# Optimization experiments

Measured on AMD Instinct MI355X. Metric: run time of the kernel, lower is better.

The kernel has to match this reference:

```python
import math
import jax, jax.numpy as jnp
from jax import lax

D_MODEL = 2048
BATCH = 16
SEQ = 2048
DEPTH = 1

GRID_W = 64
CTX_LEN = 256
D_SSM = 1024
GROUP_CH = 16
SSM_GROUPS = D_SSM // GROUP_CH
SSM_STATE = 64
N_DIR = 2
DT_MIN = 1e-3
DT_MAX = 1e-1
N_HEADS = 8
HEAD_DIM = 64
V_DIM = 2 * HEAD_DIM
D_QK = N_HEADS * 2 * HEAD_DIM
D_ATTN = N_HEADS * V_DIM
ATTN_SCALE = HEAD_DIM ** -0.5
ROPE_AXIS_DIM = HEAD_DIM // 2
ROPE_BASE = 10000.0
Q_BLOCK = 128
D_FF = ((8 * D_MODEL + 3 * 256 - 1) // (3 * 256)) * 256
D_IN = D_SSM + 2 * D_QK + D_ATTN + 2 * D_MODEL
IN_SPLITS = (D_SSM, D_SSM + D_QK, D_SSM + 2 * D_QK, D_SSM + 2 * D_QK + D_ATTN,
             D_SSM + 2 * D_QK + D_ATTN + D_MODEL)
EPS = 1e-6


def rms_norm(x, g):
    xf = x.astype(jnp.float32)
    y = xf * lax.rsqrt(jnp.mean(xf * xf, axis=-1, keepdims=True) + EPS)
    return (y * g.astype(jnp.float32)).astype(x.dtype)


def modulate(h, shift, scale):
    return h * (1.0 + scale) + shift


def axial_rope_tables(rows):
    row = jnp.repeat(jnp.arange(rows, dtype=jnp.float32), GRID_W)
    col = jnp.tile(jnp.arange(GRID_W, dtype=jnp.float32), rows)
    inv = 1.0 / (ROPE_BASE ** (jnp.arange(0, ROPE_AXIS_DIM, 2, dtype=jnp.float32) / ROPE_AXIS_DIM))
    ang_r = (row[:, None] * inv)[:, None, None, :]
    ang_c = (col[:, None] * inv)[:, None, None, :]
    return jnp.cos(ang_r), jnp.sin(ang_r), jnp.cos(ang_c), jnp.sin(ang_c)


def rope_half(x, cos, sin):
    x1, x2 = jnp.split(x, 2, axis=-1)
    return jnp.concatenate([x1 * cos - x2 * sin, x2 * cos + x1 * sin], axis=-1)


def apply_axial_rope(x, tables):
    cos_r, sin_r, cos_c, sin_c = tables
    xr, xc = jnp.split(x.astype(jnp.float32), 2, axis=-1)
    out = jnp.concatenate([rope_half(xr, cos_r, sin_r), rope_half(xc, cos_c, sin_c)], axis=-1)
    return out.astype(x.dtype)


def s5_discretise(a_re, a_im, log_dt, b_re, b_im):
    lam = lax.complex(a_re.astype(jnp.float32), a_im.astype(jnp.float32))
    dt = jnp.exp(log_dt.astype(jnp.float32))[:, None]
    lam_bar = jnp.exp(lam * dt)
    b = lax.complex(b_re.astype(jnp.float32), b_im.astype(jnp.float32))
    b_bar = ((lam_bar - 1.0) / lam)[..., None] * b
    return lam_bar, b_bar


def linear_scan(lam_bar, bu):
    a = jnp.broadcast_to(lam_bar, (1, bu.shape[1]) + lam_bar.shape)

    def combine(e1, e2):
        a1, b1 = e1
        a2, b2 = e2
        return a2 * a1, a2 * b1 + b2

    _, states = lax.associative_scan(combine, (a, bu), axis=1)
    return states


def s5_glu(y, w_glu, b_glu, dtype):
    z = jax.nn.gelu(y)
    return (z * jax.nn.sigmoid(z @ w_glu + b_glu)).astype(dtype)


def s5_branch(u_c, u_l, a_re, a_im, log_dt, b_re, b_im, c_re, c_im, d_skip, w_glu, b_glu, with_ctx):
    bsz, lc, _ = u_c.shape
    n_lat = u_l.shape[1]
    uc = u_c.astype(jnp.float32).reshape(bsz, lc, SSM_GROUPS, GROUP_CH)
    ul = u_l.astype(jnp.float32).reshape(bsz, n_lat, SSM_GROUPS, GROUP_CH)
    ys_c, ys_l = [], []
    for direction in range(N_DIR):
        rev = direction == 1
        lam_bar, b_bar = s5_discretise(a_re[direction], a_im[direction], log_dt[direction],
                                       b_re[direction], b_im[direction])
        c_mat = lax.complex(c_re[direction].astype(jnp.float32), c_im[direction].astype(jnp.float32))
        uc_d = jnp.flip(uc, axis=1) if rev else uc
        ul_d = jnp.flip(ul, axis=1) if rev else ul
        bu_c = jnp.einsum('blgc,gpc->blgp', uc_d.astype(jnp.complex64), b_bar)
        st_c = linear_scan(lam_bar, bu_c)
        bu_l = jnp.einsum('blgc,gpc->blgp', ul_d.astype(jnp.complex64), b_bar)
        bu_l = bu_l.at[:, 0].add(lam_bar * st_c[:, -1])
        st_l = linear_scan(lam_bar, bu_l)
        yl = jnp.real(jnp.einsum('blgp,gcp->blgc', st_l, c_mat))
        ys_l.append(jnp.flip(yl, axis=1) if rev else yl)
        if with_ctx:
            yc = jnp.real(jnp.einsum('blgp,gcp->blgc', st_c, c_mat))
            ys_c.append(jnp.flip(yc, axis=1) if rev else yc)
    d = d_skip.astype(jnp.float32).reshape(SSM_GROUPS, GROUP_CH)
    y_l = (ys_l[0] + ys_l[1] + d * ul).reshape(bsz, n_lat, D_SSM)
    y_l = s5_glu(y_l, w_glu, b_glu, u_l.dtype)
    y_c = None
    if with_ctx:
        y_c = (ys_c[0] + ys_c[1] + d * uc).reshape(bsz, lc, D_SSM)
        y_c = s5_glu(y_c, w_glu, b_glu, u_c.dtype)
    return y_c, y_l


def diff_attention(q, k, v, lam):
    s = jnp.einsum('bqhmd,bkhmd->bhmqk', q, k).astype(jnp.float32) * ATTN_SCALE
    p = jax.nn.softmax(s, axis=-1)
    p = p[:, :, 0] - lam * p[:, :, 1]
    return jnp.einsum('bhqk,bkhe->bqhe', p.astype(v.dtype), v)


def blocked_diff_attention(q, k, v, lam):
    bsz, n_lat, heads = q.shape[:3]
    nb = n_lat // Q_BLOCK
    qb = jnp.moveaxis(q.reshape(bsz, nb, Q_BLOCK, heads, 2, HEAD_DIM), 1, 0)
    ob = lax.map(lambda blk: diff_attention(blk, k, v, lam), qb)
    return jnp.moveaxis(ob, 0, 1).reshape(bsz, n_lat, heads, V_DIM)


def head_out(o, g, lam_init):
    return (rms_norm(o, g) * (1.0 - lam_init)).reshape(o.shape[0], o.shape[1], D_ATTN)


def branch_merge(y_ssm, o_attn, g_s, g_a, w_ps, w_pa, w_o):
    merged = jax.nn.sigmoid(g_s) * (y_ssm @ w_ps) + jax.nn.sigmoid(g_a) * (o_attn @ w_pa)
    return merged @ w_o


def swiglu(h, w_in, w_out):
    gate, up = jnp.split(h @ w_in, 2, axis=-1)
    return (jax.nn.silu(gate) * up) @ w_out


def setup_inputs(seed: int = 0) -> dict:
    key = jax.random.key(seed)
    ks = jax.random.split(key, 32)
    f32 = jnp.float32

    def nrm(k, shape, s):
        return jax.random.normal(k, shape, f32) * s

    ssm_shape = (DEPTH, N_DIR, SSM_GROUPS, SSM_STATE)
    return {
        "x": nrm(ks[0], (BATCH, SEQ, D_MODEL), 1.0),
        "c": nrm(ks[1], (BATCH, D_MODEL), 1.0),
        "ctx": nrm(ks[2], (BATCH, CTX_LEN, D_MODEL), 1.0),
        "c_ctx": nrm(ks[3], (D_MODEL,), 1.0),
        "w_ada": nrm(ks[4], (DEPTH, D_MODEL, 6 * D_MODEL), 0.5 * D_MODEL ** -0.5),
        "b_ada": nrm(ks[5], (DEPTH, 6 * D_MODEL), 0.02),
        "norm1_g": 1.0 + nrm(ks[6], (DEPTH, D_MODEL), 0.02),
        "w_in": nrm(ks[7], (DEPTH, D_MODEL, D_IN), D_MODEL ** -0.5),
        "ssm_a_re": -0.5 + nrm(ks[8], ssm_shape, 0.01),
        "ssm_a_im": jnp.pi * jnp.arange(SSM_STATE, dtype=f32) + nrm(ks[9], ssm_shape, 0.01),
        "ssm_log_dt": jax.random.uniform(ks[10], (DEPTH, N_DIR, SSM_GROUPS), f32,
                                         math.log(DT_MIN), math.log(DT_MAX)),
        "ssm_b_re": nrm(ks[11], ssm_shape + (GROUP_CH,), (2 * GROUP_CH) ** -0.5),
        "ssm_b_im": nrm(ks[12], ssm_shape + (GROUP_CH,), (2 * GROUP_CH) ** -0.5),
        "ssm_c_re": nrm(ks[13], (DEPTH, N_DIR, SSM_GROUPS, GROUP_CH, SSM_STATE), (2 * SSM_STATE) ** -0.5),
        "ssm_c_im": nrm(ks[14], (DEPTH, N_DIR, SSM_GROUPS, GROUP_CH, SSM_STATE), (2 * SSM_STATE) ** -0.5),
        "ssm_d": nrm(ks[15], (DEPTH, D_SSM), 1.0),
        "w_glu": nrm(ks[16], (DEPTH, D_SSM, D_SSM), D_SSM ** -0.5),
        "b_glu": nrm(ks[17], (DEPTH, D_SSM), 0.02),
        "lambda_q1": nrm(ks[18], (DEPTH, HEAD_DIM), 0.1),
        "lambda_k1": nrm(ks[19], (DEPTH, HEAD_DIM), 0.1),
        "lambda_q2": nrm(ks[20], (DEPTH, HEAD_DIM), 0.1),
        "lambda_k2": nrm(ks[21], (DEPTH, HEAD_DIM), 0.1),
        "subln_g": 1.0 + nrm(ks[22], (DEPTH, V_DIM), 0.02),
        "w_proj_ssm": nrm(ks[23], (DEPTH, D_SSM, D_MODEL), D_SSM ** -0.5),
        "w_proj_attn": nrm(ks[24], (DEPTH, D_ATTN, D_MODEL), D_ATTN ** -0.5),
        "w_out": nrm(ks[25], (DEPTH, D_MODEL, D_MODEL), D_MODEL ** -0.5),
        "norm2_g": 1.0 + nrm(ks[26], (DEPTH, D_MODEL), 0.02),
        "w_ffn_in": nrm(ks[27], (DEPTH, D_MODEL, 2 * D_FF), D_MODEL ** -0.5),
        "w_ffn_out": nrm(ks[28], (DEPTH, D_FF, D_MODEL), D_FF ** -0.5),
        "norm_f_g": 1.0 + nrm(ks[29], (D_MODEL,), 0.02),
    }


def reference(x, c, ctx, c_ctx, w_ada, b_ada, norm1_g, w_in, ssm_a_re, ssm_a_im, ssm_log_dt,
              ssm_b_re, ssm_b_im, ssm_c_re, ssm_c_im, ssm_d, w_glu, b_glu,
              lambda_q1, lambda_k1, lambda_q2, lambda_k2, subln_g,
              w_proj_ssm, w_proj_attn, w_out, norm2_g, w_ffn_in, w_ffn_out, norm_f_g):
    bsz, n_lat, _ = x.shape
    n_ctx = ctx.shape[1]
    rows = n_lat // GRID_W
    rope = axial_rope_tables(rows)
    silu_c = jax.nn.silu(c)
    silu_cc = jax.nn.silu(c_ctx)

    for li in range(DEPTH):
        with_ctx = li < DEPTH - 1
        lam_init = 0.8 - 0.6 * math.exp(-0.3 * li)
        mod = silu_c @ w_ada[li] + b_ada[li]
        mod_c = silu_cc @ w_ada[li] + b_ada[li]
        sh1, sc1, g1, sh2, sc2, g2 = jnp.split(mod[:, None, :], 6, axis=-1)
        sh1c, sc1c, g1c, sh2c, sc2c, g2c = jnp.split(mod_c, 6, axis=-1)

        h = modulate(rms_norm(x, norm1_g[li]), sh1, sc1)
        hc = modulate(rms_norm(ctx, norm1_g[li]), sh1c, sc1c)
        u, q, k, v, g_s, g_a = jnp.split(h @ w_in[li], IN_SPLITS, axis=-1)
        uc, qc, kc, vc, g_sc, g_ac = jnp.split(hc @ w_in[li], IN_SPLITS, axis=-1)

        y_ssm_c, y_ssm = s5_branch(uc, u, ssm_a_re[li], ssm_a_im[li], ssm_log_dt[li],
                                   ssm_b_re[li], ssm_b_im[li], ssm_c_re[li], ssm_c_im[li],
                                   ssm_d[li], w_glu[li], b_glu[li], with_ctx)

        lq1 = lambda_q1[li].astype(jnp.float32)
# ... rest of the reference not shown
```

## Files before the change

### kernel.hip

```cpp
#include <hip/hip_runtime.h>
#include <hip/hip_cooperative_groups.h>
#include <cstdio>
#include <cstdint>
namespace cg = cooperative_groups;

#define LAS __attribute__((address_space(3)))
#define DI __device__ __forceinline__
typedef unsigned short bf16_t;
typedef short bf16x8 __attribute__((ext_vector_type(8)));
typedef float f32x4 __attribute__((ext_vector_type(4)));
typedef float f32x16 __attribute__((ext_vector_type(16)));
typedef unsigned u32x4 __attribute__((ext_vector_type(4)));
typedef unsigned u32x2 __attribute__((ext_vector_type(2)));
typedef float f32x2_t __attribute__((ext_vector_type(2)));
typedef __bf16 bf16x2_t __attribute__((ext_vector_type(2)));

constexpr int DM = 2048, NB = 16, SEQ = 2048, LCTX = 256, MLAT = NB * SEQ, MCTX = NB * LCTX, MTOT = MLAT + MCTX;
constexpr int KVLEN = SEQ + LCTX;
constexpr int DFF = 5632, DIN = 8192, NMOD = 6 * DM;
constexpr int TCH = 32;
constexpr int UROWS_PAD = 1280, UK = 768;
constexpr float QSCALE = 0.125f * 1.4426950408889634f;
constexpr int NTHREADS = 512;
constexpr int LDS_BYTES = 147456;
// ... 80 lines not shown
        for (int b = 0; b < 2; ++b)
#pragma unroll
            for (int m = 0; m < 4; ++m)
#pragma unroll
                for (int n = 0; n < 2; ++n) acc[a][b][m][n] = (f32x4){0.f, 0.f, 0.f, 0.f};
    bf16x8 At[4][2], B0[2][2], B1[2][2];
    const char* cA = PG8_UA(cur); const char* cB = PG8_UB(cur);
    PG8_STAGE(PG8_SB(0, 0), cB, voffB); PG8_STAGE(PG8_SB(0, 1), cB + hsB, voffB); PG8_STAGE(PG8_SA(0, 0), cA, voffA); PG8_STAGE(PG8_SA(0, 1), cA + hsA, voffA);
    if (wr == 1) PG8_BAR;
    PG8_WAIT_V(2); PG8_BAR;
    PG8_STAGE(PG8_SB(1, 0), cB + kstep, voffB); PG8_STAGE(PG8_SA(1, 0), cA + kstep, voffA); PG8_STAGE(PG8_SB(1, 1), cB + hsB + kstep, voffB);
    PG8_WAIT_V(6); PG8_BAR;
    for (;;) {
        const bool has_next = S.next(ui + 1, nxt);
        const char* nA = has_next ? PG8_UA(nxt) : cA; const char* nB = has_next ? PG8_UB(nxt) : cB;
        for (int t = 0; t < nt; t += 2) {
            const bool last = (t == nt - 2);
            const char* a1 = cA + (size_t)(t + 1) * kstep;
            const char* a2 = last ? nA : cA + (size_t)(t + 2) * kstep; const char* b2 = last ? nB : cB + (size_t)(t + 2) * kstep;
            const char* a3 = a2 + kstep; const char* b3 = b2 + kstep;
            PG8_LDB(B0, 0, 0); PG8_LDB(B1, 0, 1); PG8_SCHED; PG8_LDA(At, 0, 0); PG8_STAGE(PG8_SA(1, 1), a1 + hsA, voffA);
            PG8_WAIT_V(8); PG8_WAIT_L(0); PG8_BAR; PG8_MMA(0, 0, At, B0); PG8_MMA(0, 1, At, B1); PG8_BAR; PG8_SCHED;
            PG8_LDA(At, 0, 1); PG8_STAGE(PG8_SB(0, 0), b2, voffB); PG8_STAGE(PG8_SB(0, 1), b2 + hsB, voffB); PG8_STAGE(PG8_SA(0, 0), a2, voffA);
            PG8_WAIT_V(8); PG8_WAIT_L(0); PG8_BAR; PG8_MMA(1, 0, At, B0); PG8_MMA(1, 1, At, B1); PG8_BAR; PG8_SCHED;
            PG8_LDB(B0, 1, 0); PG8_LDB(B1, 1, 1); PG8_SCHED; PG8_LDA(At, 1, 0); PG8_STAGE(PG8_SA(0, 1), a2 + hsA, voffA);
            PG8_WAIT_V(8); PG8_WAIT_L(0); PG8_BAR; PG8_MMA(0, 0, At, B0); PG8_MMA(0, 1, At, B1); PG8_BAR; PG8_SCHED;
            PG8_LDA(At, 1, 1); PG8_STAGE(PG8_SB(1, 0), b3, voffB); PG8_STAGE(PG8_SB(1, 1), b3 + hsB, voffB); PG8_STAGE(PG8_SA(1, 0), a3, voffA);
            PG8_WAIT_V(8); PG8_WAIT_L(0); PG8_BAR; PG8_MMA(1, 0, At, B0); PG8_MMA(1, 1, At, B1); PG8_BAR; PG8_SCHED;
        }
        if (wr == 0) PG8_BAR;
        E(acc, cur, wr, wc, fr, fq);
        if (!has_next) break;
#pragma unroll
        for (int a = 0; a < 2; ++a)
#pragma unroll
            for (int b = 0; b < 2; ++b)
#pragma unroll
                for (int m = 0; m < 4; ++m)
#pragma unroll
                    for (int n = 0; n < 2; ++n) acc[a][b][m][n] = (f32x4){0.f, 0.f, 0.f, 0.f};
        cur = nxt; cA = nA; cB = nB; ++ui;
        if (wr == 1) PG8_BAR;
    }
// ... 9 lines not shown
#undef PG8_WAIT_L
#undef PG8_BAR
#undef PG8_SCHED
#undef PG8_UA
#undef PG8_UB
}

#define EPI_ARGS const f32x4 (&acc)[2][2][4][2], const Unit& u, int wr, int wc, int fr, int fq
#define EPI_ROWS _Pragma("unroll") for (int ai = 0; ai < 2; ++ai) _Pragma("unroll") for (int m = 0; m < 4; ++m)
#define EPI_BJ _Pragma("unroll") for (int bj = 0; bj < 2; ++bj)
DI u32x4 pk8(const f32x4 a, const f32x4 b) { u32x4 r; r.x = pk2(a[0], a[1]); r.y = pk2(a[2], a[3]); r.z = pk2(b[0], b[1]); r.w = pk2(b[2], b[3]); return r; }
DI void unpk8(const u32x4 w, f32x4& a, f32x4& b) { a[0] = bf2f(w.x & 0xffffu); a[1] = bf2f(w.x >> 16); a[2] = bf2f(w.y & 0xffffu); a[3] = bf2f(w.y >> 16); b[0] = bf2f(w.z & 0xffffu); b[1] = bf2f(w.z >> 16); b[2] = bf2f(w.w & 0xffffu); b[3] = bf2f(w.w >> 16); }
DI f32x4 sig4(const f32x4 v) { f32x4 s; s[0] = sigmoidf_(v[0]); s[1] = sigmoidf_(v[1]); s[2] = sigmoidf_(v[2]); s[3] = sigmoidf_(v[3]); return s; }

struct EpiInProj {
    bf16_t *Ug, *Q, *Kb, *Vt, *SGs, *SGa; const float* rope;
    DI void operator()(EPI_ARGS) const {
        const int pn = u.pn; const int rbase = u.pm * 256 + wr * 64 + fr;
        EPI_ROWS {
            const int r = rbase + ai * 128 + m * 16;
            const bool lat = r < MLAT;
            int b, t; if (lat) { b = r >> 11; t = r & 2047; } else { const int rr = r - MLAT; b = rr >> 8; t = rr & 255; }
            if (pn < 4) {
                EPI_BJ { const int col = pn * 256 + bj * 128 + wc * 32 + fq * 8; const int g = col >> 4, cc = col & 15;
                    bf16_t* p = Ug + (size_t)g * (UROWS_PAD * UK) + (size_t)(r >> 5) * UK + (r & 31) * 16 + cc; *(u32x4*)p = pk8(acc[ai][bj][m][0], acc[ai][bj][m][1]); }
            } else if (pn < 12) {
                const bool isq = pn < 8;
                const int pos = (wc & 1) ? (t & 63) : (t >> 6);
                const f32x4* rp = (const f32x4*)(rope + (pos * 16 + (fq & 1) * 8) * 2);
                f32x4 cs[4];
// ... 18 lines not shown
                }
            } else if (pn < 16) {
                const int kvpos = lat ? t : SEQ + t;
                EPI_BJ { const int colv = (pn - 12) * 256 + bj * 128 + wc * 32 + fq * 8; bf16_t* p = Vt + (size_t)(b * 1024 + colv) * KVLEN + kvpos;
                    const f32x4 v0 = acc[ai][bj][m][0], v1 = acc[ai][bj][m][1];
                    p[0] = f2bf1(v0[0]); p[KVLEN] = f2bf1(v0[1]); p[2 * KVLEN] = f2bf1(v0[2]); p[3 * KVLEN] = f2bf1(v0[3]);
                    p[4 * KVLEN] = f2bf1(v1[0]); p[5 * KVLEN] = f2bf1(v1[1]); p[6 * KVLEN] = f2bf1(v1[2]); p[7 * KVLEN] = f2bf1(v1[3]); }
            } else {
                bf16_t* dst = (pn < 24 ? SGs : SGa) + (size_t)r * 2048 + (pn - (pn < 24 ? 16 : 24)) * 256;
                EPI_BJ { const int col = bj * 128 + wc * 32 + fq * 8; *(u32x4*)(dst + col) = pk8(sig4(acc[ai][bj][m][0]), sig4(acc[ai][bj][m][1])); }
            }
        }
    }
};
struct EpiSsm1 {
    float* S;
    DI void operator()(EPI_ARGS) const {
        EPI_ROWS { const int r = u.pm * 256 + wr * 64 + fr + ai * 128 + m * 16; float* rowp = S + ((size_t)u.bz * UROWS_PAD + r) * 256;
            EPI_BJ { const int col = bj * 128 + wc * 32 + fq * 8; *(f32x4*)(rowp + col) = acc[ai][bj][m][0]; *(f32x4*)(rowp + col + 4) = acc[ai][bj][m][1]; } }
    }
};
DI float gelu_tanh(float y) { const float a = 1.5957691216057308f * (y + 0.044715f * y * y * y); return y * sigmoidf_(a); }
DI f32x4 gelu4(const f32x4 v) { f32x4 z; z[0] = gelu_tanh(v[0]); z[1] = gelu_tanh(v[1]); z[2] = gelu_tanh(v[2]); z[3] = gelu_tanh(v[3]); return z; }
struct EpiSsm3 {
    bf16_t* Z;
    DI void operator()(EPI_ARGS) const {
        EPI_ROWS { const int r = u.pm * 256 + wr * 64 + fr + ai * 128 + m * 16;
            EPI_BJ { const int coln = u.pn * 256 + bj * 128 + wc * 32 + fq * 8; const int t = coln >> 4, c = coln & 15;
                *(u32x4*)(Z + (size_t)(r * TCH + t) * 1024 + u.bz * 16 + c) = pk8(gelu4(acc[ai][bj][m][0]), gelu4(acc[ai][bj][m][1])); } }
    }
};
struct EpiGlu {
    const bf16_t* Z; const float* bglu; bf16_t* Y;
    DI void operator()(EPI_ARGS) const {
        EPI_ROWS { const int r = u.pm * 256 + wr * 64 + fr + ai * 128 + m * 16;
            EPI_BJ { const int col = u.pn * 256 + bj * 128 + wc * 32 + fq * 8; const f32x4 b0 = *(const f32x4*)(bglu + col), b1 = *(const f32x4*)(bglu + col + 4);
                f32x4 z0, z1; unpk8(*(const u32x4*)(Z + (size_t)r * 1024 + col), z0, z1);
                *(u32x4*)(Y + (size_t)r * 1024 + col) = pk8(z0 * sig4(acc[ai][bj][m][0] + b0), z1 * sig4(acc[ai][bj][m][1] + b1)); } }
    }
};
struct EpiProj1 {
    const bf16_t* SG; bf16_t* tmp;
    DI void operator()(EPI_ARGS) const {
        EPI_ROWS { const int r = u.pm * 256 + wr * 64 + fr + ai * 128 + m * 16;
            EPI_BJ { const int col = u.pn * 256 + bj * 128 + wc * 32 + fq * 8; f32x4 s0, s1; unpk8(*(const u32x4*)(SG + (size_t)r * 2048 + col), s0, s1);
                *(u32x4*)(tmp + (size_t)r * 2048 + col) = pk8(s0 * acc[ai][bj][m][0], s1 * acc[ai][bj][m][1]); } }
    }
};
struct EpiProj2 {
    const bf16_t* SG; const bf16_t* tmp; bf16_t* Mg;
    DI void operator()(EPI_ARGS) const {
        EPI_ROWS { const int r = u.pm * 256 + wr * 64 + fr + ai * 128 + m * 16;
            EPI_BJ { const int col = u.pn * 256 + bj * 128 + wc * 32 + fq * 8; f32x4 s0, s1, t0, t1; unpk8(*(const u32x4*)(SG + (size_t)r * 2048 + col), s0, s1);
                unpk8(*(const u32x4*)(tmp + (size_t)r * 2048 + col), t0, t1);
                *(u32x4*)(Mg + (size_t)r * 2048 + col) = pk8(t0 + s0 * acc[ai][bj][m][0], t1 + s1 * acc[ai][bj][m][1]); } }
    }
};
struct EpiResid {
    const float* base; const float* gate; float* out;
    DI void operator()(EPI_ARGS) const {
        EPI_ROWS { const int r = u.pm * 256 + wr * 64 + fr + ai * 128 + m * 16; const float* gp = gate + (size_t)(r >> 11) * NMOD;
            EPI_BJ { const int col = u.pn * 256 + bj * 128 + wc * 32 + fq * 8; const f32x4 g0 = *(const f32x4*)(gp + col), g1 = *(const f32x4*)(gp + col + 4);
                const float* bp = base + (size_t)r * 2048 + col; const f32x4 b0 = *(const f32x4*)(bp), b1 = *(const f32x4*)(bp + 4);
                float* op = out + (size_t)r * 2048 + col; *(f32x4*)(op) = b0 + g0 * acc[ai][bj][m][0]; *(f32x4*)(op + 4) = b1 + g1 * acc[ai][bj][m][1]; } }
    }
};
struct EpiFfnIn {
    bf16_t* Hd;
    DI void operator()(EPI_ARGS) const {
        EPI_ROWS { const int r = u.pm * 256 + wr * 64 + fr + ai * 128 + m * 16;
            const int col = u.pn * 128 + wc * 32 + fq * 8;
            const f32x4 g0 = acc[ai][0][m][0], g1 = acc[ai][0][m][1];
            *(u32x4*)(Hd + (size_t)r * DFF + col) = pk8(g0 * sig4(g0) * acc[ai][1][m][0], g1 * sig4(g1) * acc[ai][1][m][1]); }
    }
};
}

namespace att {
constexpr int KROWB = 272, VROWB = 144, KT_BYTES = 64 * KROWB, VT_BYTES = 128 * VROWB, BUF = KT_BYTES + VT_BYTES, XCH_OFF = 2 * BUF;
#define MFMA32(a, b, c) __builtin_amdgcn_mfma_f32_32x32x16_bf16((a), (b), (c), 0, 0, 0)
DI void attn_phase(LAS unsigned char* lds, const bf16_t* Q, const bf16_t* Kb, const bf16_t* Vt, bf16_t* O, const float* subln, const float* lamp, int G, int cblk) {
    const int tid = threadIdx.x, lane = tid & 63, w = __builtin_amdgcn_readfirstlane(tid >> 6), q32 = lane & 31, hi = lane >> 5;
    const int map = w >> 2;
    const float lam = lamp[0];
    const int krow = (q32 & ~12) | ((q32 & 4) << 1) | ((q32 & 8) >> 1);
    const int kdst = (tid >> 4) * KROWB + (tid & 15) * 16;
    const int vdst = KT_BYTES + (tid >> 3) * VROWB + (tid & 7) * 16;
    const int kfo = krow * KROWB + (map * 64 + hi * 8) * 2;
    const int vfo = KT_BYTES + q32 * VROWB + hi * 16;
    for (int L = cblk; L < NB * 8 * 16; L += G) {
        const int bh = L >> 4, qb = L & 15, b = bh >> 3, h = bh & 7;
        const int qrow = b * SEQ + qb * 128 + (w & 3) * 32 + q32;
        bf16x8 qf[4];
        { const bf16_t* qp = Q + (size_t)qrow * 1024 + h * 128 + map * 64 + hi * 8;
#pragma unroll
          for (int ds = 0; ds < 4; ++ds) qf[ds] = *(const bf16x8*)(qp + ds * 16); }
        const bf16_t* ksrc = Kb + ((size_t)(b * KVLEN) + (tid >> 4)) * 1024 + h * 128 + (tid & 15) * 8;
        const bf16_t* vsrc = Vt + ((size_t)(bh * 128) + (tid >> 3)) * KVLEN + (tid & 7) * 8;
        u32x4 kr0, kr1, vr0, vr1;
        kr0 = *(const u32x4*)(ksrc); kr1 = *(const u32x4*)(ksrc + 32 * 1024); vr0 = *(const u32x4*)(vsrc); vr1 = *(const u32x4*)(vsrc + (size_t)64 * KVLEN);
        *(LAS u32x4*)(lds + kdst) = kr0; *(LAS u32x4*)(lds + kdst + 32 * KROWB) = kr1; *(LAS u32x4*)(lds + vdst) = vr0; *(LAS u32x4*)(lds + vdst + 64 * VROWB) = vr1;
        __syncthreads();
        f32x16 o[4];
#pragma unroll
        for (int db = 0; db < 4; ++db)
#pragma unroll
            for (int r = 0; r < 16; ++r) o[db][r] = 0.f;
        float mrun = -1e30f, lsum = 0.f;
        for (int t = 0; t < KVLEN / 64; ++t) {
            const bool more = (t + 1 < KVLEN / 64);
            if (more) { const bf16_t* kp = ksrc + (size_t)(t + 1) * 64 * 1024; const bf16_t* vp = vsrc + (t + 1) * 64;
                kr0 = *(const u32x4*)(kp); kr1 = *(const u32x4*)(kp + 32 * 1024); vr0 = *(const u32x4*)(vp); vr1 = *(const u32x4*)(vp + (size_t)64 * KVLEN); }
            LAS unsigned char* bufp = lds + (t & 1) * BUF;
            f32x16 st[2];
#pragma unroll
            for (int kb = 0; kb < 2; ++kb) {
#pragma unroll
                for (int r = 0; r < 16; ++r) st[kb][r] = 0.f;
#pragma unroll
                for (int ds = 0; ds < 4; ++ds) { const bf16x8 a = *(const LAS bf16x8*)(bufp + kfo + kb * 32 * KROWB + ds * 32); st[kb] = MFMA32(a, qf[ds], st[kb]); }
            }
            float mx = st[0][0];
#pragma unroll
            for (int r = 1; r < 16; ++r) mx = fmaxf(mx, st[0][r]);
#pragma unroll
            for (int r = 0; r < 16; ++r) mx = fmaxf(mx, st[1][r]);
            mx = fmaxf(mx, __shfl_xor(mx, 32));
            if (__any(mx > mrun + 8.f)) {
                const float mn = fmaxf(mrun, mx); const float al = __builtin_amdgcn_exp2f(mrun - mn); lsum *= al; mrun = mn;
#pragma unroll
                for (int db = 0; db < 4; ++db)
#pragma unroll
                    for (int r = 0; r < 16; ++r) o[db][r] *= al;
            }
            float ps = 0.f;
#pragma unroll
            for (int kb = 0; kb < 2; ++kb)
#pragma unroll
                for (int r = 0; r < 16; ++r) { const float p = __builtin_amdgcn_exp2f(st[kb][r] - mrun); st[kb][r] = p; ps += p; }
            lsum += ps;
#pragma unroll
            for (int kb = 0; kb < 2; ++kb)
#pragma unroll
                for (int s = 0; s < 2; ++s) {
                    u32x4 pw; pw.x = pk2(st[kb][8 * s + 0], st[kb][8 * s + 1]); pw.y = pk2(st[kb][8 * s + 2], st[kb][8 * s + 3]); pw.z = pk2(st[kb][8 * s + 4], st[kb][8 * s + 5]); pw.w = pk2(st[kb][8 * s + 6], st[kb][8 * s + 7]);
                    const bf16x8 pb = __builtin_bit_cast(bf16x8, pw);
#pragma unroll
                    for (int db = 0; db < 4; ++db) { const bf16x8 a = *(const LAS bf16x8*)(bufp + vfo + db * 32 * VROWB + kb * 64 + s * 32); o[db] = MFMA32(a, pb, o[db]); }
                }
            if (more) { LAS unsigned char* nb = lds + ((t + 1) & 1) * BUF;
                *(LAS u32x4*)(nb + kdst) = kr0; *(LAS u32x4*)(nb + kdst + 32 * KROWB) = kr1; *(LAS u32x4*)(nb + vdst) = vr0; *(LAS u32x4*)(nb + vdst + 64 * VROWB) = vr1; }
            __syncthreads();
        }
        lsum += __shfl_xor(lsum, 32);
        const float inv = 1.f / lsum;
        LAS float* xp = (LAS float*)(lds + XCH_OFF) + ((w & 3) * 64) * 64 + lane;
        if (map == 1) {
#pragma unroll
            for (int db = 0; db < 4; ++db)
#pragma unroll
                for (int r = 0; r < 16; ++r) xp[(db * 16 + r) * 64] = o[db][r] * inv;
        }
        __syncthreads();
        if (map == 0) {
            float ss = 0.f;
#pragma unroll
            for (int db = 0; db < 4; ++db)
#pragma unroll
                for (int r = 0; r < 16; ++r) { const float v = o[db][r] * inv - lam * xp[(db * 16 + r) * 64]; o[db][r] = v; ss += v * v; }
            ss += __shfl_xor(ss, 32);
            const float rstd = rsqrtf(ss * (1.f / 128.f) + 1e-6f) * 0.8f;
            bf16_t* op = O + (size_t)qrow * 1024 + h * 128;
#pragma unroll
            for (int db = 0; db < 4; ++db)
#pragma unroll
                for (int r4 = 0; r4 < 4; ++r4) { const int d0 = 32 * db + 8 * r4 + 4 * hi; const f32x4 gv = *(const f32x4*)(subln + d0); f32x4 v;
                    v[0] = o[db][4 * r4 + 0] * rstd * gv[0]; v[1] = o[db][4 * r4 + 1] * rstd * gv[1]; v[2] = o[db][4 * r4 + 2] * rstd * gv[2]; v[3] = o[db][4 * r4 + 3] * rstd * gv[3];
                    *(u32x2*)(op + d0) = pk4(v); }
        }
    }
}
}

struct Args { const float* in[30]; float* out; unsigned char* ws; int ph_lo, ph_hi, seg, pad; };

DI void transpose_item(const float* W, int K, int Nsrc, bf16_t* WT, int dest_n0, int src_n0, int k0, LAS float* scr, int lane) {
#pragma unroll 8
// ... 172 lines not shown
#pragma unroll
    for (int j = 0; j < 8; ++j) { const int c = 4 * lane + 256 * j; const f32x4 g4 = *(const f32x4*)(gv + c), s4 = *(const f32x4*)(sh + c), c4 = *(const f32x4*)(sc + c);
        const f32x4 y = (v[j] * rstd * g4) * (c4 + 1.f) + s4; *(u32x2*)(orow + c) = pk4(y); }
}

constexpr int NPH = 14;
__global__ void __launch_bounds__(NTHREADS, 2) fwd_kernel(Args args) {
    extern __shared__ __attribute__((aligned(16))) unsigned char lds_raw[];
    LAS unsigned char* lds = (LAS unsigned char*)lds_raw;
    cg::grid_group grid = cg::this_grid();
    const int tid = threadIdx.x, lane = tid & 63, wave = __builtin_amdgcn_readfirstlane(tid >> 6);
    const int G = gridDim.x, cb = blockIdx.x;
    const int gw = cb * 8 + wave, NGW = G * 8;
    unsigned char* ws = args.ws;
    const float* x = args.in[0]; float* out = args.out;
    bf16_t* Wt_in = (bf16_t*)(ws + WS_WIN); bf16_t* Wt_glu = (bf16_t*)(ws + WS_WGLU); bf16_t* Wt_ps = (bf16_t*)(ws + WS_WPS); bf16_t* Wt_pa = (bf16_t*)(ws + WS_WPA);
    bf16_t* Wt_out = (bf16_t*)(ws + WS_WOUT); bf16_t* Wt_fi = (bf16_t*)(ws + WS_WFI); bf16_t* Wt_fo = (bf16_t*)(ws + WS_WFO);
    bf16_t* Bt3 = (bf16_t*)(ws + WS_BT3); bf16_t* Bt1 = (bf16_t*)(ws + WS_BT1);
    float* mod = (float*)(ws + WS_MOD); float* rope = (float*)(ws + WS_ROPE); float* lamS = (float*)(ws + WS_LAMS); float* lamT = (float*)(ws + WS_LAMT);
    bf16_t* Hb = (bf16_t*)(ws + WS_H); bf16_t* Oatt = (bf16_t*)(ws + WS_OATT); bf16_t* Yssm = (bf16_t*)(ws + WS_YSSM); bf16_t* H2 = (bf16_t*)(ws + WS_H2);
    bf16_t* Ug = (bf16_t*)(ws + WS_UG); float* Sst = (float*)(ws + WS_S); bf16_t* Vt = (bf16_t*)(ws + WS_VT); bf16_t* tmp = (bf16_t*)(ws + WS_TMP); bf16_t* Hid = (bf16_t*)(ws + WS_HID);
    bf16_t* Qb = (bf16_t*)(ws + WS_Q); bf16_t* Zb = (bf16_t*)(ws + WS_Z); bf16_t* Kb = (bf16_t*)(ws + WS_K); bf16_t* Mg = (bf16_t*)(ws + WS_MERGED);
    bf16_t* SGs = (bf16_t*)(ws + WS_SGS); bf16_t* SGa = (bf16_t*)(ws + WS_SGA);
    const int lo = args.ph_lo, hi_ph = args.ph_hi;
#define IN(k) (lo <= (k) && (k) < hi_ph)
#define SEAM(k) do { if (IN(k) && IN((k) + 1)) grid.sync(); } while (0)

    if (IN(0)) {
        if (cb == 0) {
            for (int idx = tid; idx < 64 * 16; idx += NTHREADS) { const int pos = idx >> 4, f = idx & 15; const float inv = powf(10000.f, -(float)f / 16.f); const float a = (float)pos * inv; rope[idx * 2] = cosf(a); rope[idx * 2 + 1] = sinf(a); }
            if (tid == 0) { float s1 = 0.f, s2 = 0.f; for (int i = 0; i < 64; ++i) { s1 += args.in[18][i] * args.in[19][i]; s2 += args.in[20][i] * args.in[21][i]; } lamS[0] = expf(s1) - expf(s2) + 0.2f; }
        }
        {
            constexpr int T0 = 32 * 128, T1 = 16 * 16, T2 = 16 * 32, T3 = 16 * 32, T4 = 32 * 32, T5 = 32 * 176, T6 = 88 * 32;
            constexpr int NITEMS = 64 + 96 + (T0 + T1 + T2 + T3 + T4 + T5 + T6) / 8;
            LAS int* qslot = (LAS int*)(lds + LDS_BYTES - 16);
            int* ctr = (int*)(ws + WS_CTR) + args.seg * 16;
            LAS float* scr = (LAS float*)(lds + wave * 16640);
            for (;;) {
                __syncthreads();
                if (tid == 0) *qslot = atomicAdd(ctr, 1);
                __syncthreads();
                const int it = *qslot;
                if (it >= NITEMS) break;
                if (it < 64) { if (args.pad & 1) ssm_coef_item(lds, args.in, Bt3, Bt1, lamT, it); }
                else if (it < 160) { if (args.pad & 2) mod_item128(lds, args.in[1], args.in[3], args.in[4], args.in[5], mod, it - 64); }
                else if (args.pad & 4) {
                    int r = (it - 160) * 8 + wave;
                    if (r < T0) { const int nblk = 128, kb = r / nblk, nb = r % nblk; transpose_tile64(args.in[7], DM, DIN, Wt_in, nb * 64, nb * 64, kb * 64, scr, lane); }
                    else if ((r -= T0) < T1) { const int nblk = 16, kb = r / nblk, nb = r % nblk; transpose_tile64(args.in[16], 1024, 1024, Wt_glu, nb * 64, nb * 64, kb * 64, scr, lane); }
                    else if ((r -= T1) < T2) { const int nblk = 32, kb = r / nblk, nb = r % nblk; transpose_tile64(args.in[23], 1024, DM, Wt_ps, nb * 64, nb * 64, kb * 64, scr, lane); }
                    else if ((r -= T2) < T3) { const int nblk = 32, kb = r / nblk, nb = r % nblk; transpose_tile64(args.in[24], 1024, DM, Wt_pa, nb * 64, nb * 64, kb * 64, scr, lane); }
                    else if ((r -= T3) < T4) { const int nblk = 32, kb = r / nblk, nb = r % nblk; transpose_tile64(args.in[25], DM, DM, Wt_out, nb * 64, nb * 64, kb * 64, scr, lane); }
                    else if ((r -= T4) < T5) { const int nblk = 176, kb = r / nblk, nb = r % nblk; const int n0 = nb * 64, tile = n0 >> 8, within = n0 & 255;
                        const int src = within < 128 ? tile * 128 + within : DFF + tile * 128 + (within - 128);
                        transpose_tile64(args.in[27], DM, 2 * DFF, Wt_fi, n0, src, kb * 64, scr, lane); }
                    else { r -= T5; const int nblk = 32, kb = r / nblk, nb = r % nblk; transpose_tile64(args.in[28], DFF, DM, Wt_fo, nb * 64, nb * 64, kb * 64, scr, lane); }
                }
            }
        }
    }
    SEAM(0);
    if (IN(1)) {
        for (int row = gw; row < MTOT; row += NGW) {
            const float* xr = row < MLAT ? x + (size_t)row * DM : args.in[2] + (size_t)(row - MLAT) * DM;
            const float* mr = mod + (size_t)(row < MLAT ? (row >> 11) : 16) * NMOD;
            normmod_row(xr, args.in[6], mr, mr + DM, Hb + (size_t)row * DM, lane);
// ... 27 lines not shown
            for (int kk = 0; kk < 64; ++kk) { const int k = d ? 63 - kk : kk; const int row = b * 64 + k; bf16_t* up = Up + (size_t)row * UK; up[0] = f2bf1(hr); up[64] = f2bf1(hi);
                const float* sp = Sg + (size_t)row * 256; const float sr = sp[0], si = sp[64];
                const float nr = lr * hr - li * hi + sr, ni = lr * hi + li * hr + si; hr = nr; hi = ni; }
        }
        att::attn_phase(lds, Qb, Kb, Vt, Oatt, args.in[22], lamS, G, cb);
    }
    SEAM(4);
    if (IN(5)) {
        pg8::Gemm g{Ug, Bt3, UK, UK, UK, (size_t)UROWS_PAD * UK, (size_t)512 * UK};
        pg8::EpiSsm3 E{Zb};
        pg8::StaticOrder S; S.init(4, 2, 64, G, cb); pg8::gemm_phase(lds, g, S, E);
    }
    SEAM(5);
    if (IN(6)) {
        pg8::Gemm g{Zb, Wt_glu, 1024, 1024, 1024, 0, 0};
        pg8::EpiGlu E{Zb, args.in[17], Yssm};
        pg8::StaticOrder S; S.init(MLAT / 256, 4, 1, G, cb); pg8::gemm_phase(lds, g, S, E);
    }
    SEAM(6);
    if (IN(7)) {
        pg8::Gemm g{Yssm, Wt_ps, 1024, 1024, 1024, 0, 0};
        pg8::EpiProj1 E{SGs, tmp};
        pg8::StaticOrder S; S.init(MLAT / 256, 8, 1, G, cb); pg8::gemm_phase(lds, g, S, E);
    }
    SEAM(7);
    if (IN(8)) {
        pg8::Gemm g{Oatt, Wt_pa, 1024, 1024, 1024, 0, 0};
        pg8::EpiProj2 E{SGa, tmp, Mg};
        pg8::StaticOrder S; S.init(MLAT / 256, 8, 1, G, cb); pg8::gemm_phase(lds, g, S, E);
    }
    SEAM(8);
    if (IN(9)) {
        pg8::Gemm g{Mg, Wt_out, DM, DM, DM, 0, 0};
        pg8::EpiResid E{x, mod + 2 * DM, out};
        pg8::StaticOrder S; S.init(MLAT / 256, 8, 1, G, cb); pg8::gemm_phase(lds, g, S, E);
    }
    SEAM(9);
    if (IN(10)) {
        for (int row = gw; row < MLAT; row += NGW) { const float* mr = mod + (size_t)(row >> 11) * NMOD; normmod_row(out + (size_t)row * DM, args.in[26], mr + 3 * DM, mr + 4 * DM, H2 + (size_t)row * DM, lane); }
    }
    SEAM(10);
    if (IN(11)) {
        pg8::Gemm g{H2, Wt_fi, DM, DM, DM, 0, 0};
        pg8::EpiFfnIn E{Hid};
        pg8::StaticOrder S; S.init(MLAT / 256, 44, 1, G, cb); pg8::gemm_phase(lds, g, S, E);
    }
    SEAM(11);
    if (IN(12)) {
        pg8::Gemm g{Hid, Wt_fo, DFF, DFF, DFF, 0, 0};
        pg8::EpiResid E{out, mod + 5 * DM, out};
        pg8::StaticOrder S; S.init(MLAT / 256, 8, 1, G, cb); pg8::gemm_phase(lds, g, S, E);
    }
    SEAM(12);
    if (IN(13)) {
        const float* gf = args.in[29];
        for (int row = gw; row < MLAT; row += NGW) {
            float* xr = out + (size_t)row * DM; f32x4 v[8]; float ss = 0.f;
#pragma unroll
            for (int j = 0; j < 8; ++j) { v[j] = *(const f32x4*)(xr + 4 * lane + 256 * j); ss += (v[j][0] * v[j][0] + v[j][1] * v[j][1]) + (v[j][2] * v[j][2] + v[j][3] * v[j][3]); }
            const float rstd = rsqrtf(wave_sum(ss) * (1.f / DM) + 1e-6f);
#pragma unroll
            for (int j = 0; j < 8; ++j) { const int c = 4 * lane + 256 * j; const f32x4 g4 = *(const f32x4*)(gf + c); *(f32x4*)(xr + c) = v[j] * rstd * g4; }
        }
    }
#undef IN
#undef SEAM
}

#ifndef SEGMENTS
#define SEGMENTS 0, 14, 7, -1
#endif
extern "C" void kernel_launch(void* const* d_in, const int* in_sizes, int n_in, void* d_out, int out_size, void* d_ws, size_t ws_size, hipStream_t stream) {
    static int grid = 0;
    if (grid == 0) {
        if (n_in != 30 || out_size != MLAT * DM || ws_size < WS_END) { fprintf(stderr, "kernel_launch: unexpected shapes (n_in %d out %d ws %zu)\n", n_in, out_size, ws_size); grid = -1; return; }
        int dev = 0, cus = 0, per_cu = 0;
        (void)hipGetDevice(&dev);
        (void)hipDeviceGetAttribute(&cus, hipDeviceAttributeMultiprocessorCount, dev);
        if (hipFuncSetAttribute((const void*)fwd_kernel, hipFuncAttributeMaxDynamicSharedMemorySize, LDS_BYTES) != hipSuccess) { fprintf(stderr, "kernel_launch: hipFuncSetAttribute failed\n"); grid = -1; return; }
        if (hipOccupancyMaxActiveBlocksPerMultiprocessor(&per_cu, (const void*)fwd_kernel, NTHREADS, LDS_BYTES) != hipSuccess || per_cu < 1) { fprintf(stderr, "kernel_launch: occupancy query says %d\n", per_cu); per_cu = 1; }
        (void)hipGetLastError();
// ... 17 lines not shown
```

Before: 4.977 ms.

## Fuse SSM and attention branch projections into one K-concatenated GEMM with mid-loop gating

The separate SSM and attention output projections, with their tmp round-trip, become one GEMM over a concatenated [Yssm|Oatt] buffer with K=2048. Stacked weights let the SSM half's accumulator be rescaled mid-loop by s/a, so a final multiply by a yields s*P_s + a*P_a. This drops one grid-wide phase, one barrier and the intermediate tmp traffic, at the cost of a reciprocal of the sigmoid gate that can lose precision when the gate is tiny. Attention also gets an XCD-aware block remap and hoisted LDS fragment loads with sched barriers, and workspace pointers become macros to ease register pressure.

```diff
diff --git a/kernel.hip b/kernel.hip
--- a/kernel.hip
+++ b/kernel.hip
@@ -118,7 +118,8 @@
     for (;;) {
         const bool has_next = S.next(ui + 1, nxt);
         const char* nA = has_next ? PG8_UA(nxt) : cA; const char* nB = has_next ? PG8_UB(nxt) : cB;
-        for (int t = 0; t < nt; t += 2) {
+        const int nt_first = Epi::MID ? (nt >> 1) : nt;
+        for (int t = 0; t < nt_first; t += 2) {
             const bool last = (t == nt - 2);
             const char* a1 = cA + (size_t)(t + 1) * kstep;
             const char* a2 = last ? nA : cA + (size_t)(t + 2) * kstep; const char* b2 = last ? nB : cB + (size_t)(t + 2) * kstep;
@@ -131,6 +132,23 @@
             PG8_WAIT_V(8); PG8_WAIT_L(0); PG8_BAR; PG8_MMA(0, 0, At, B0); PG8_MMA(0, 1, At, B1); PG8_BAR; PG8_SCHED;
             PG8_LDA(At, 1, 1); PG8_STAGE(PG8_SB(1, 0), b3, voffB); PG8_STAGE(PG8_SB(1, 1), b3 + hsB, voffB); PG8_STAGE(PG8_SA(1, 0), a3, voffA);
             PG8_WAIT_V(8); PG8_WAIT_L(0); PG8_BAR; PG8_MMA(1, 0, At, B0); PG8_MMA(1, 1, At, B1); PG8_BAR; PG8_SCHED;
+        }
+        if constexpr (Epi::MID) {
+            E.mid(acc, cur, wr, wc, fr, fq);
+            for (int t = nt_first; t < nt; t += 2) {
+            const bool last = (t == nt - 2);
+            const char* a1 = cA + (size_t)(t + 1) * kstep;
+            const char* a2 = last ? nA : cA + (size_t)(t + 2) * kstep; const char* b2 = last ? nB : cB + (size_t)(t + 2) * kstep;
+            const char* a3 = a2 + kstep; const char* b3 = b2 + kstep;
+            PG8_LDB(B0, 0, 0); PG8_LDB(B1, 0, 1); PG8_SCHED; PG8_LDA(At, 0, 0); PG8_STAGE(PG8_SA(1, 1), a1 + hsA, voffA);
+            PG8_WAIT_V(8); PG8_WAIT_L(0); PG8_BAR; PG8_MMA(0, 0, At, B0); PG8_MMA(0, 1, At, B1); PG8_BAR; PG8_SCHED;
+            PG8_LDA(At, 0, 1); PG8_STAGE(PG8_SB(0, 0), b2, voffB); PG8_STAGE(PG8_SB(0, 1), b2 + hsB, voffB); PG8_STAGE(PG8_SA(0, 0), a2, voffA);
+            PG8_WAIT_V(8); PG8_WAIT_L(0); PG8_BAR; PG8_MMA(1, 0, At, B0); PG8_MMA(1, 1, At, B1); PG8_BAR; PG8_SCHED;
+            PG8_LDB(B0, 1, 0); PG8_LDB(B1, 1, 1); PG8_SCHED; PG8_LDA(At, 1, 0); PG8_STAGE(PG8_SA(0, 1), a2 + hsA, voffA);
+            PG8_WAIT_V(8); PG8_WAIT_L(0); PG8_BAR; PG8_MMA(0, 0, At, B0); PG8_MMA(0, 1, At, B1); PG8_BAR; PG8_SCHED;
+            PG8_LDA(At, 1, 1); PG8_STAGE(PG8_SB(1, 0), b3, voffB); PG8_STAGE(PG8_SB(1, 1), b3 + hsB, voffB); PG8_STAGE(PG8_SA(1, 0), a3, voffA);
+            PG8_WAIT_V(8); PG8_WAIT_L(0); PG8_BAR; PG8_MMA(1, 0, At, B0); PG8_MMA(1, 1, At, B1); PG8_BAR; PG8_SCHED;
+            }
         }
         if (wr == 0) PG8_BAR;
         E(acc, cur, wr, wc, fr, fq);
@@ -170,6 +188,7 @@
 DI f32x4 sig4(const f32x4 v) { f32x4 s; s[0] = sigmoidf_(v[0]); s[1] = sigmoidf_(v[1]); s[2] = sigmoidf_(v[2]); s[3] = sigmoidf_(v[3]); return s; }
 
 struct EpiInProj {
+    static constexpr bool MID = false;
     bf16_t *Ug, *Q, *Kb, *Vt, *SGs, *SGa; const float* rope;
     DI void operator()(EPI_ARGS) const {
         const int pn = u.pn; const int rbase = u.pm * 256 + wr * 64 + fr;
@@ -218,6 +237,7 @@
     }
 };
 struct EpiSsm1 {
+    static constexpr bool MID = false;
     float* S;
     DI void operator()(EPI_ARGS) const {
         EPI_ROWS { const int r = u.pm * 256 + wr * 64 + fr + ai * 128 + m * 16; float* rowp = S + ((size_t)u.bz * UROWS_PAD + r) * 256;
@@ -227,6 +247,7 @@
 DI float gelu_tanh(float y) { const float a = 1.5957691216057308f * (y + 0.044715f * y * y * y); return y * sigmoidf_(a); }
 DI f32x4 gelu4(const f32x4 v) { f32x4 z; z[0] = gelu_tanh(v[0]); z[1] = gelu_tanh(v[1]); z[2] = gelu_tanh(v[2]); z[3] = gelu_tanh(v[3]); return z; }
 struct EpiSsm3 {
+    static constexpr bool MID = false;
     bf16_t* Z;
     DI void operator()(EPI_ARGS) const {
         EPI_ROWS { const int r = u.pm * 256 + wr * 64 + fr + ai * 128 + m * 16;
@@ -235,15 +256,17 @@
     }
 };
 struct EpiGlu {
+    static constexpr bool MID = false;
     const bf16_t* Z; const float* bglu; bf16_t* Y;
     DI void operator()(EPI_ARGS) const {
         EPI_ROWS { const int r = u.pm * 256 + wr * 64 + fr + ai * 128 + m * 16;
             EPI_BJ { const int col = u.pn * 256 + bj * 128 + wc * 32 + fq * 8; const f32x4 b0 = *(const f32x4*)(bglu + col), b1 = *(const f32x4*)(bglu + col + 4);
                 f32x4 z0, z1; unpk8(*(const u32x4*)(Z + (size_t)r * 1024 + col), z0, z1);
-                *(u32x4*)(Y + (size_t)r * 1024 + col) = pk8(z0 * sig4(acc[ai][bj][m][0] + b0), z1 * sig4(acc[ai][bj][m][1] + b1)); } }
+                *(u32x4*)(Y + (size_t)r * 2048 + col) = pk8(z0 * sig4(acc[ai][bj][m][0] + b0), z1 * sig4(acc[ai][bj][m][1] + b1)); } }
     }
 };
 struct EpiProj1 {
+    static constexpr bool MID = false;
     const bf16_t* SG; bf16_t* tmp;
     DI void operator()(EPI_ARGS) const {
         EPI_ROWS { const int r = u.pm * 256 + wr * 64 + fr + ai * 128 + m * 16;
@@ -252,6 +275,7 @@
     }
 };
 struct EpiProj2 {
+    static constexpr bool MID = false;
     const bf16_t* SG; const bf16_t* tmp; bf16_t* Mg;
     DI void operator()(EPI_ARGS) const {
         EPI_ROWS { const int r = u.pm * 256 + wr * 64 + fr + ai * 128 + m * 16;
@@ -260,7 +284,24 @@
                 *(u32x4*)(Mg + (size_t)r * 2048 + col) = pk8(t0 + s0 * acc[ai][bj][m][0], t1 + s1 * acc[ai][bj][m][1]); } }
     }
 };
+struct EpiMerge {
+    static constexpr bool MID = true;
+    const bf16_t* SGs; const bf16_t* SGa; bf16_t* Mg;
+    DI void mid(f32x4 (&acc)[2][2][4][2], const Unit& u, int wr, int wc, int fr, int fq) const {
+        EPI_ROWS { const int r = u.pm * 256 + wr * 64 + fr + ai * 128 + m * 16;
+            EPI_BJ { const int col = u.pn * 256 + bj * 128 + wc * 32 + fq * 8; f32x4 s0, s1, a0, a1; unpk8(*(const u32x4*)(SGs + (size_t)r * 2048 + col), s0, s1); unpk8(*(const u32x4*)(SGa + (size_t)r * 2048 + col), a0, a1);
+#pragma unroll
+                for (int i = 0; i < 4; ++i) { acc[ai][bj][m][0][i] *= s0[i] * __builtin_amdgcn_rcpf(fmaxf(a0[i], 1e-20f)); acc[ai][bj][m][1][i] *= s1[i] * __builtin_amdgcn_rcpf(fmaxf(a1[i], 1e-20f)); }
+                asm volatile("" ::: "memory"); } }
+    }
+    DI void operator()(EPI_ARGS) const {
+        EPI_ROWS { const int r = u.pm * 256 + wr * 64 + fr + ai * 128 + m * 16;
+            EPI_BJ { const int col = u.pn * 256 + bj * 128 + wc * 32 + fq * 8; f32x4 a0, a1; unpk8(*(const u32x4*)(SGa + (size_t)r * 2048 + col), a0, a1);
+                *(u32x4*)(Mg + (size_t)r * 2048 + col) = pk8(a0 * acc[ai][bj][m][0], a1 * acc[ai][bj][m][1]); } }
+    }
+};
 struct EpiResid {
+    static constexpr bool MID = false;
     const float* base; const float* gate; float* out;
     DI void operator()(EPI_ARGS) const {
         EPI_ROWS { const int r = u.pm * 256 + wr * 64 + fr + ai * 128 + m * 16; const float* gp = gate + (size_t)(r >> 11) * NMOD;
@@ -270,6 +311,7 @@
     }
 };
 struct EpiFfnIn {
+    static constexpr bool MID = false;
     bf16_t* Hd;
     DI void operator()(EPI_ARGS) const {
         EPI_ROWS { const int r = u.pm * 256 + wr * 64 + fr + ai * 128 + m * 16;
@@ -292,7 +334,8 @@
     const int vdst = KT_BYTES + (tid >> 3) * VROWB + (tid & 7) * 16;
     const int kfo = krow * KROWB + (map * 64 + hi * 8) * 2;
     const int vfo = KT_BYTES + q32 * VROWB + hi * 16;
-    for (int L = cblk; L < NB * 8 * 16; L += G) {
+    const int vcu = (G % 8 == 0) ? (cblk % 8) * (G / 8) + cblk / 8 : cblk;
+    for (int L = vcu; L < NB * 8 * 16; L += G) {
         const int bh = L >> 4, qb = L & 15, b = bh >> 3, h = bh & 7;
         const int qrow = b * SEQ + qb * 128 + (w & 3) * 32 + q32;
         bf16x8 qf[4];
@@ -317,13 +360,18 @@
                 kr0 = *(const u32x4*)(kp); kr1 = *(const u32x4*)(kp + 32 * 1024); vr0 = *(const u32x4*)(vp); vr1 = *(const u32x4*)(vp + (size_t)64 * KVLEN); }
             LAS unsigned char* bufp = lds + (t & 1) * BUF;
             f32x16 st[2];
-#pragma unroll
-            for (int kb = 0; kb < 2; ++kb) {
-#pragma unroll
-                for (int r = 0; r < 16; ++r) st[kb][r] = 0.f;
-#pragma unroll
-                for (int ds = 0; ds < 4; ++ds) { const bf16x8 a = *(const LAS bf16x8*)(bufp + kfo + kb * 32 * KROWB + ds * 32); st[kb] = MFMA32(a, qf[ds], st[kb]); }
-            }
+            bf16x8 kf[8];
+#pragma unroll
+            for (int i = 0; i < 8; ++i) kf[i] = *(const LAS bf16x8*)(bufp + kfo + (i >> 2) * 32 * KROWB + (i & 3) * 32);
+            __builtin_amdgcn_sched_barrier(0);
+#pragma unroll
+            for (int r = 0; r < 16; ++r) { st[0][r] = 0.f; st[1][r] = 0.f; }
+#pragma unroll
+            for (int ds = 0; ds < 4; ++ds) { st[0] = MFMA32(kf[ds], qf[ds], st[0]); st[1] = MFMA32(kf[4 + ds], qf[ds], st[1]); }
+            bf16x8 vf[16];
+#pragma unroll
+            for (int i = 0; i < 8; ++i) vf[i] = *(const LAS bf16x8*)(bufp + vfo + (i & 3) * 32 * VROWB + (i >> 2) * 32);
+            __builtin_amdgcn_sched_barrier(0);
             float mx = st[0][0];
 #pragma unroll
             for (int r = 1; r < 16; ++r) mx = fmaxf(mx, st[0][r]);
@@ -344,13 +392,15 @@
                 for (int r = 0; r < 16; ++r) { const float p = __builtin_amdgcn_exp2f(st[kb][r] - mrun); st[kb][r] = p; ps += p; }
             lsum += ps;
 #pragma unroll
+            for (int i = 8; i < 16; ++i) vf[i] = *(const LAS bf16x8*)(bufp + vfo + (i & 3) * 32 * VROWB + (i >> 2) * 32);
+#pragma unroll
             for (int kb = 0; kb < 2; ++kb)
 #pragma unroll
                 for (int s = 0; s < 2; ++s) {
                     u32x4 pw; pw.x = pk2(st[kb][8 * s + 0], st[kb][8 * s + 1]); pw.y = pk2(st[kb][8 * s + 2], st[kb][8 * s + 3]); pw.z = pk2(st[kb][8 * s + 4], st[kb][8 * s + 5]); pw.w = pk2(st[kb][8 * s + 6], st[kb][8 * s + 7]);
                     const bf16x8 pb = __builtin_bit_cast(bf16x8, pw);
 #pragma unroll
-                    for (int db = 0; db < 4; ++db) { const bf16x8 a = *(const LAS bf16x8*)(bufp + vfo + db * 32 * VROWB + kb * 64 + s * 32); o[db] = MFMA32(a, pb, o[db]); }
+                    for (int db = 0; db < 4; ++db) o[db] = MFMA32(vf[(kb * 2 + s) * 4 + db], pb, o[db]);
                 }
             if (more) { LAS unsigned char* nb = lds + ((t + 1) & 1) * BUF;
                 *(LAS u32x4*)(nb + kdst) = kr0; *(LAS u32x4*)(nb + kdst + 32 * KROWB) = kr1; *(LAS u32x4*)(nb + vdst) = vr0; *(LAS u32x4*)(nb + vdst + 64 * VROWB) = vr1; }
@@ -374,7 +424,7 @@
                 for (int r = 0; r < 16; ++r) { const float v = o[db][r] * inv - lam * xp[(db * 16 + r) * 64]; o[db][r] = v; ss += v * v; }
             ss += __shfl_xor(ss, 32);
             const float rstd = rsqrtf(ss * (1.f / 128.f) + 1e-6f) * 0.8f;
-            bf16_t* op = O + (size_t)qrow * 1024 + h * 128;
+            bf16_t* op = O + (size_t)qrow * 2048 + 1024 + h * 128;
 #pragma unroll
             for (int db = 0; db < 4; ++db)
 #pragma unroll
@@ -577,14 +627,34 @@
     const int gw = cb * 8 + wave, NGW = G * 8;
     unsigned char* ws = args.ws;
     const float* x = args.in[0]; float* out = args.out;
-    bf16_t* Wt_in = (bf16_t*)(ws + WS_WIN); bf16_t* Wt_glu = (bf16_t*)(ws + WS_WGLU); bf16_t* Wt_ps = (bf16_t*)(ws + WS_WPS); bf16_t* Wt_pa = (bf16_t*)(ws + WS_WPA);
-    bf16_t* Wt_out = (bf16_t*)(ws + WS_WOUT); bf16_t* Wt_fi = (bf16_t*)(ws + WS_WFI); bf16_t* Wt_fo = (bf16_t*)(ws + WS_WFO);
-    bf16_t* Bt3 = (bf16_t*)(ws + WS_BT3); bf16_t* Bt1 = (bf16_t*)(ws + WS_BT1);
-    float* mod = (float*)(ws + WS_MOD); float* rope = (float*)(ws + WS_ROPE); float* lamS = (float*)(ws + WS_LAMS); float* lamT = (float*)(ws + WS_LAMT);
-    bf16_t* Hb = (bf16_t*)(ws + WS_H); bf16_t* Oatt = (bf16_t*)(ws + WS_OATT); bf16_t* Yssm = (bf16_t*)(ws + WS_YSSM); bf16_t* H2 = (bf16_t*)(ws + WS_H2);
-    bf16_t* Ug = (bf16_t*)(ws + WS_UG); float* Sst = (float*)(ws + WS_S); bf16_t* Vt = (bf16_t*)(ws + WS_VT); bf16_t* tmp = (bf16_t*)(ws + WS_TMP); bf16_t* Hid = (bf16_t*)(ws + WS_HID);
-    bf16_t* Qb = (bf16_t*)(ws + WS_Q); bf16_t* Zb = (bf16_t*)(ws + WS_Z); bf16_t* Kb = (bf16_t*)(ws + WS_K); bf16_t* Mg = (bf16_t*)(ws + WS_MERGED);
-    bf16_t* SGs = (bf16_t*)(ws + WS_SGS); bf16_t* SGa = (bf16_t*)(ws + WS_SGA);
+#define Wt_in ((bf16_t*)(ws + WS_WIN))
+#define Wt_glu ((bf16_t*)(ws + WS_WGLU))
+#define Wt_ps ((bf16_t*)(ws + WS_WPS))
+#define Wt_pa ((bf16_t*)(ws + WS_WPA))
+#define Wt_out ((bf16_t*)(ws + WS_WOUT))
+#define Wt_fi ((bf16_t*)(ws + WS_WFI))
+#define Wt_fo ((bf16_t*)(ws + WS_WFO))
+#define Bt3 ((bf16_t*)(ws + WS_BT3))
+#define Bt1 ((bf16_t*)(ws + WS_BT1))
+#define mod ((float*)(ws + WS_MOD))
+#define rope ((float*)(ws + WS_ROPE))
+#define lamS ((float*)(ws + WS_LAMS))
+#define lamT ((float*)(ws + WS_LAMT))
+#define Hb ((bf16_t*)(ws + WS_H))
+#define Oatt ((bf16_t*)(ws + WS_OATT))
+#define Yssm ((bf16_t*)(ws + WS_YSSM))
+#define H2 ((bf16_t*)(ws + WS_H2))
+#define Ug ((bf16_t*)(ws + WS_UG))
+#define Sst ((float*)(ws + WS_S))
+#define Vt ((bf16_t*)(ws + WS_VT))
+#define tmp ((bf16_t*)(ws + WS_TMP))
+#define Hid ((bf16_t*)(ws + WS_HID))
+#define Qb ((bf16_t*)(ws + WS_Q))
+#define Zb ((bf16_t*)(ws + WS_Z))
+#define Kb ((bf16_t*)(ws + WS_K))
+#define Mg ((bf16_t*)(ws + WS_MERGED))
+#define SGs ((bf16_t*)(ws + WS_SGS))
+#define SGa ((bf16_t*)(ws + WS_SGA))
     const int lo = args.ph_lo, hi_ph = args.ph_hi;
 #define IN(k) (lo <= (k) && (k) < hi_ph)
 #define SEAM(k) do { if (IN(k) && IN((k) + 1)) grid.sync(); } while (0)
@@ -612,8 +682,8 @@
                     int r = (it - 160) * 8 + wave;
                     if (r < T0) { const int nblk = 128, kb = r / nblk, nb = r % nblk; transpose_tile64(args.in[7], DM, DIN, Wt_in, nb * 64, nb * 64, kb * 64, scr, lane); }
                     else if ((r -= T0) < T1) { const int nblk = 16, kb = r / nblk, nb = r % nblk; transpose_tile64(args.in[16], 1024, 1024, Wt_glu, nb * 64, nb * 64, kb * 64, scr, lane); }
-                    else if ((r -= T1) < T2) { const int nblk = 32, kb = r / nblk, nb = r % nblk; transpose_tile64(args.in[23], 1024, DM, Wt_ps, nb * 64, nb * 64, kb * 64, scr, lane); }
-                    else if ((r -= T2) < T3) { const int nblk = 32, kb = r / nblk, nb = r % nblk; transpose_tile64(args.in[24], 1024, DM, Wt_pa, nb * 64, nb * 64, kb * 64, scr, lane); }
+                    else if ((r -= T1) < T2) { const int nblk = 32, kb = r / nblk, nb = r % nblk; transpose_tile64(args.in[23], 2048, DM, Wt_ps, nb * 64, nb * 64, kb * 64, scr, lane); }
+                    else if ((r -= T2) < T3) { const int nblk = 32, kb = r / nblk, nb = r % nblk; transpose_tile64(args.in[24], 2048, DM, Wt_ps + 1024, nb * 64, nb * 64, kb * 64, scr, lane); }
                     else if ((r -= T3) < T4) { const int nblk = 32, kb = r / nblk, nb = r % nblk; transpose_tile64(args.in[25], DM, DM, Wt_out, nb * 64, nb * 64, kb * 64, scr, lane); }
                     else if ((r -= T4) < T5) { const int nblk = 176, kb = r / nblk, nb = r % nblk; const int n0 = nb * 64, tile = n0 >> 8, within = n0 & 255;
                         const int src = within < 128 ? tile * 128 + within : DFF + tile * 128 + (within - 128);
@@ -671,22 +741,16 @@
     SEAM(5);
     if (IN(6)) {
         pg8::Gemm g{Zb, Wt_glu, 1024, 1024, 1024, 0, 0};
-        pg8::EpiGlu E{Zb, args.in[17], Yssm};
+        pg8::EpiGlu E{Zb, args.in[17], Oatt};
         pg8::StaticOrder S; S.init(MLAT / 256, 4, 1, G, cb); pg8::gemm_phase(lds, g, S, E);
     }
     SEAM(6);
     if (IN(7)) {
-        pg8::Gemm g{Yssm, Wt_ps, 1024, 1024, 1024, 0, 0};
-        pg8::EpiProj1 E{SGs, tmp};
+        pg8::Gemm g{Oatt, Wt_ps, DM, DM, DM, 0, 0};
+        pg8::EpiMerge E{SGs, SGa, Mg};
         pg8::StaticOrder S; S.init(MLAT / 256, 8, 1, G, cb); pg8::gemm_phase(lds, g, S, E);
     }
     SEAM(7);
-    if (IN(8)) {
-        pg8::Gemm g{Oatt, Wt_pa, 1024, 1024, 1024, 0, 0};
-        pg8::EpiProj2 E{SGa, tmp, Mg};
-        pg8::StaticOrder S; S.init(MLAT / 256, 8, 1, G, cb); pg8::gemm_phase(lds, g, S, E);
-    }
-    SEAM(8);
     if (IN(9)) {
         pg8::Gemm g{Mg, Wt_out, DM, DM, DM, 0, 0};
         pg8::EpiResid E{x, mod + 2 * DM, out};
@@ -694,7 +758,8 @@
     }
     SEAM(9);
     if (IN(10)) {
-        for (int row = gw; row < MLAT; row += NGW) { const float* mr = mod + (size_t)(row >> 11) * NMOD; normmod_row(out + (size_t)row * DM, args.in[26], mr + 3 * DM, mr + 4 * DM, H2 + (size_t)row * DM, lane); }
+        int ln = threadIdx.x & 63; asm volatile("" : "+v"(ln));
+        for (int row = gw; row < MLAT; row += NGW) { const float* mr = mod + (size_t)(row >> 11) * NMOD; normmod_row(out + (size_t)row * DM, args.in[26], mr + 3 * DM, mr + 4 * DM, H2 + (size_t)row * DM, ln); }
     }
     SEAM(10);
     if (IN(11)) {
@@ -710,18 +775,46 @@
     }
     SEAM(12);
     if (IN(13)) {
-        const float* gf = args.in[29];
+        const float* gf = args.in[29]; int ln = threadIdx.x & 63; asm volatile("" : "+v"(ln));
         for (int row = gw; row < MLAT; row += NGW) {
             float* xr = out + (size_t)row * DM; f32x4 v[8]; float ss = 0.f;
 #pragma unroll
-            for (int j = 0; j < 8; ++j) { v[j] = *(const f32x4*)(xr + 4 * lane + 256 * j); ss += (v[j][0] * v[j][0] + v[j][1] * v[j][1]) + (v[j][2] * v[j][2] + v[j][3] * v[j][3]); }
+            for (int j = 0; j < 8; ++j) { v[j] = *(const f32x4*)(xr + 4 * ln + 256 * j); ss += (v[j][0] * v[j][0] + v[j][1] * v[j][1]) + (v[j][2] * v[j][2] + v[j][3] * v[j][3]); }
             const float rstd = rsqrtf(wave_sum(ss) * (1.f / DM) + 1e-6f);
 #pragma unroll
-            for (int j = 0; j < 8; ++j) { const int c = 4 * lane + 256 * j; const f32x4 g4 = *(const f32x4*)(gf + c); *(f32x4*)(xr + c) = v[j] * rstd * g4; }
+            for (int j = 0; j < 8; ++j) { const int c = 4 * ln + 256 * j; const f32x4 g4 = *(const f32x4*)(gf + c); *(f32x4*)(xr + c) = v[j] * rstd * g4; }
         }
     }
 #undef IN
 #undef SEAM
+#undef Wt_in
+#undef Wt_glu
+#undef Wt_ps
+#undef Wt_pa
+#undef Wt_out
+#undef Wt_fi
+#undef Wt_fo
+#undef Bt3
+#undef Bt1
+#undef mod
+#undef rope
+#undef lamS
+#undef lamT
+#undef Hb
+#undef Oatt
+#undef Yssm
+#undef H2
+#undef Ug
+#undef Sst
+#undef Vt
+#undef tmp
+#undef Hid
+#undef Qb
+#undef Zb
+#undef Kb
+#undef Mg
+#undef SGs
+#undef SGa
 }
 
 #ifndef SEGMENTS
```

New measurement: 4.910 ms. No clear change (-1.3%).
